# Kernel tuning notes

Measured on AMD Instinct MI355X. Metric: run time of the kernel, lower is better.

## Reference

```python
"""Hybrid chunk-causal streaming encoder block.

Inputs:  x (BATCH, SEQ, D_MODEL) float32; positions (BATCH, SEQ) int32 absolute stream frame indices.
Per layer l:
  h   = RMSNorm(x)
  cols = h @ W_in   (one combined input projection, columns partitioned among MLA, GLA and branch gates)
  y_A = multi-head latent attention (low-rank q / kv latents, decoupled rotary key), block-causal over CHUNK-frame chunks
  y_B = gated linear attention (low-rank data-dependent decay), chunk-level forward recurrence
  x   = x + W_out( sigmoid(c_A) * (y_A W_A) + sigmoid(c_B) * (y_B W_B) )
  x   = x + PEER(RMSNorm(x))   product-key retrieval over PEER_NKEYS**2 single-neuron experts
Output: RMSNorm_final(x), shape (BATCH, SEQ, D_MODEL).
"""
import jax
import jax.numpy as jnp
from jax import lax
import numpy as np

D_MODEL = 1024
BATCH = 2
SEQ = 8192
DEPTH = 1

CHUNK = 64
Q_BLOCK = 128
EPS = 1e-6
ROPE_THETA = 10000.0

MLA_HEADS = 8
MLA_Q_RANK = 384
MLA_KV_RANK = 256
MLA_NOPE = 64
MLA_ROPE = 32
MLA_V = 64

GLA_HEADS = 4
GLA_DK = 64
GLA_DV = 128
GLA_GATE_RANK = 16
GLA_TAU = 16.0

N_BRANCH = 2

PEER_HEADS = 8
PEER_NKEYS = 128
PEER_HALF = 128
PEER_TOPK = 16
PEER_BLOCK = 128
PEER_EXPERTS = PEER_NKEYS * PEER_NKEYS

IN_SIZES = (MLA_Q_RANK, MLA_KV_RANK, MLA_ROPE, GLA_HEADS * GLA_DK, GLA_HEADS * GLA_DK, GLA_HEADS * GLA_DV, GLA_GATE_RANK, GLA_HEADS * GLA_DV, N_BRANCH * D_MODEL)
IN_WIDTH = sum(IN_SIZES)


def _split_points():
    return [int(s) for s in np.cumsum(IN_SIZES)[:-1]]


def rms_norm(x, g):
    xf = x.astype(jnp.float32)
    y = xf * lax.rsqrt(jnp.mean(xf * xf, axis=-1, keepdims=True) + EPS)
    return (y * g.astype(jnp.float32)).astype(x.dtype)


def apply_rope(x, positions):
    half = x.shape[-1] // 2
    inv_freq = ROPE_THETA ** (-jnp.arange(half, dtype=jnp.float32) / half)
    ang = positions.astype(jnp.float32)[:, :, None, None] * inv_freq
    cos, sin = jnp.cos(ang), jnp.sin(ang)
    xf = x.astype(jnp.float32)
    x1, x2 = xf[..., :half], xf[..., half:]
    return jnp.concatenate([x1 * cos - x2 * sin, x2 * cos + x1 * sin], axis=-1).astype(x.dtype)


def mla_attention(q_lat, kv_lat, k_rope, positions, g_q, w_qb, g_kv, w_kvb):
    B, S, _ = q_lat.shape
    H = MLA_HEADS
    dqk = MLA_NOPE + MLA_ROPE
    q = (rms_norm(q_lat, g_q) @ w_qb).reshape(B, S, H, dqk)
    q = jnp.concatenate([q[..., :MLA_NOPE], apply_rope(q[..., MLA_NOPE:], positions)], axis=-1)
    kv = (rms_norm(kv_lat, g_kv) @ w_kvb).reshape(B, S, H, MLA_NOPE + MLA_V)
    k_nope, v = kv[..., :MLA_NOPE], kv[..., MLA_NOPE:]
    k_pe = apply_rope(k_rope[:, :, None, :], positions)
    k = jnp.concatenate([k_nope, jnp.broadcast_to(k_pe, (B, S, H, MLA_ROPE))], axis=-1)
    scale = dqk ** -0.5
    nb = S // Q_BLOCK
    qb = q.reshape(B, nb, Q_BLOCK, H, dqk).transpose(1, 0, 2, 3, 4)
    key_chunk = jnp.arange(S) // CHUNK

    def block(args):
        qi, i = args
        q_chunk = (i * Q_BLOCK + jnp.arange(Q_BLOCK)) // CHUNK
        s = jnp.einsum('bqhd,bkhd->bhqk', qi, k, preferred_element_type=jnp.float32) * scale
        mask = key_chunk[None, :] <= q_chunk[:, None]
        s = jnp.where(mask[None, None], s, -1e30)
        p = jax.nn.softmax(s, axis=-1)
        return jnp.einsum('bhqk,bkhd->bqhd', p.astype(v.dtype), v)

    out = lax.map(block, (qb, jnp.arange(nb)))
    return out.transpose(1, 0, 2, 3, 4).reshape(B, S, H * MLA_V)


def gla_mixer(q, k, v, gate_lr, out_gate, w_a2, b_a2, g_gn):
    B, S, _ = q.shape
    H, dk, dv = GLA_HEADS, GLA_DK, GLA_DV
    nc = S // CHUNK
    f32 = jnp.float32
    qc = q.astype(f32).reshape(B, nc, CHUNK, H, dk) * (dk ** -0.5)
    kc = k.astype(f32).reshape(B, nc, CHUNK, H, dk)
    vc = v.astype(f32).reshape(B, nc, CHUNK, H, dv)
    log_a = jax.nn.log_sigmoid((gate_lr @ w_a2 + b_a2).astype(f32)) / GLA_TAU
    log_a = log_a.reshape(B, nc, CHUNK, H, dk)
    cum = jnp.cumsum(log_a, axis=2)
    cum_last = cum[:, :, -1]
    k_dec = kc * jnp.exp(cum_last[:, :, None] - cum)
    d_state = jnp.einsum('bclhk,bclhv->bchkv', k_dec, vc)
    chunk_decay = jnp.exp(cum_last)

    def step(state, inp):
        dec, ds = inp
        new = dec[..., None] * state + ds
        return new, new

    s0 = jnp.zeros((B, H, dk, dv), f32)
    _, states = lax.scan(step, s0, (chunk_decay.transpose(1, 0, 2, 3), d_state.transpose(1, 0, 2, 3, 4)))
    o = jnp.einsum('bclhk,cbhkv->bclhv', qc, states)
    o = o * lax.rsqrt(jnp.mean(o * o, axis=-1, keepdims=True) + EPS) * g_gn.astype(f32)
    o = o.reshape(B, S, H * dv) * jax.nn.silu(out_gate.astype(f32))
    return o.astype(q.dtype)


def peer_ffn(h, w_q, sub_keys, u_tab, v_tab):
    B, S, D = h.shape
    T = B * S
    PH, K = PEER_HEADS, PEER_TOPK
    hf = h.reshape(T, D)
    q = (hf @ w_q).reshape(T, PH, 2, PEER_HALF)
    scores = jnp.einsum('thpd,hpnd->thpn', q, sub_keys, preferred_element_type=jnp.float32)
    s, idx = lax.top_k(scores, K)
    cand = (s[:, :, 0, :, None] + s[:, :, 1, None, :]).reshape(T, PH, K * K)
    cand_idx = (idx[:, :, 0, :, None] * PEER_NKEYS + idx[:, :, 1, None, :]).reshape(T, PH, K * K)
    best, pos = lax.top_k(cand, K)
    expert = jnp.take_along_axis(cand_idx, pos, axis=-1)
    gate = jax.nn.softmax(best, axis=-1)
    nb = T // PEER_BLOCK

    def block(args):
        xb, eb, gb = args
        u = jnp.take(u_tab, eb, axis=0)
        a = jax.nn.gelu(jnp.einsum('td,thkd->thk', xb, u, preferred_element_type=jnp.float32), approximate=False)
        c = (a * gb).astype(h.dtype)
        return jnp.einsum('thk,thkd->td', c, jnp.take(v_tab, eb, axis=0))

    y = lax.map(block, (hf.reshape(nb, PEER_BLOCK, D), expert.reshape(nb, PEER_BLOCK, PH, K), gate.reshape(nb, PEER_BLOCK, PH, K)))
    return y.reshape(B, S, D)


def setup_inputs(seed: int = 0) -> dict:
    key = jax.random.key(seed)
    ks = jax.random.split(key, 24)
    L, D = DEPTH, D_MODEL
    f32 = jnp.float32

    def nrm(k, shape, fan_in):
        return jax.random.normal(k, shape, f32) * (fan_in ** -0.5)

    def gain(k, shape):
        return 1.0 + 0.01 * jax.random.normal(k, shape, f32)

    x = jax.random.normal(ks[0], (BATCH, SEQ, D), f32)
    offset = jax.random.randint(ks[1], (BATCH, 1), 0, 4096, dtype=jnp.int32)
    positions = offset + jnp.arange(SEQ, dtype=jnp.int32)[None, :]
    return {
        'x': x,
        'positions': positions,
        'g_mix': gain(ks[2], (L, D)),
        'w_in': nrm(ks[3], (L, D, IN_WIDTH), D),
        'g_q_lat': gain(ks[4], (L, MLA_Q_RANK)),
        'w_qb': nrm(ks[5], (L, MLA_Q_RANK, MLA_HEADS * (MLA_NOPE + MLA_ROPE)), MLA_Q_RANK),
        'g_kv_lat': gain(ks[6], (L, MLA_KV_RANK)),
        'w_kvb': nrm(ks[7], (L, MLA_KV_RANK, MLA_HEADS * (MLA_NOPE + MLA_V)), MLA_KV_RANK),
        'w_a2': nrm(ks[8], (L, GLA_GATE_RANK, GLA_HEADS * GLA_DK), GLA_GATE_RANK),
        'b_a2': 0.1 * jax.random.normal(ks[9], (L, GLA_HEADS * GLA_DK), f32),
        'g_gla': gain(ks[10], (L, GLA_HEADS, GLA_DV)),
        'w_branch_a': nrm(ks[11], (L, MLA_HEADS * MLA_V, D), MLA_HEADS * MLA_V),
        'w_branch_b': nrm(ks[12], (L, GLA_HEADS * GLA_DV, D), GLA_HEADS * GLA_DV),
        'w_out': nrm(ks[13], (L, D, D), D),
        'g_ffn': gain(ks[14], (L, D)),
        'w_peer_q': nrm(ks[15], (L, D, PEER_HEADS * 2 * PEER_HALF), D),
        'peer_sub_keys': nrm(ks[16], (L, PEER_HEADS, 2, PEER_NKEYS, PEER_HALF), PEER_HALF),
        'peer_u': nrm(ks[17], (L, PEER_EXPERTS, D), D),
        'peer_v': nrm(ks[18], (L, PEER_EXPERTS, D), PEER_HEADS * PEER_TOPK),
        'g_final': gain(ks[19], (D,)),
    }


def reference(x, positions, g_mix, w_in, g_q_lat, w_qb, g_kv_lat, w_kvb, w_a2, b_a2, g_gla, w_branch_a, w_branch_b, w_out, g_ffn, w_peer_q, peer_sub_keys, peer_u, peer_v, g_final):
    B, S, D = x.shape
    pts = _split_points()
    for l in range(DEPTH):
        h = rms_norm(x, g_mix[l])
        proj = h @ w_in[l]
        q_lat, kv_lat, k_rope, gq, gk, gv, g_lr, g_out, br = jnp.split(proj, pts, axis=-1)
        y_a = mla_attention(q_lat, kv_lat, k_rope, positions, g_q_lat[l], w_qb[l], g_kv_lat[l], w_kvb[l])
        y_b = gla_mixer(gq, gk, gv, g_lr, g_out, w_a2[l], b_a2[l], g_gla[l])
        gates = jax.nn.sigmoid(br.astype(jnp.float32)).reshape(B, S, N_BRANCH, D)
        merged = gates[:, :, 0] * (y_a @ w_branch_a[l]) + gates[:, :, 1] * (y_b @ w_branch_b[l])
        x = x + merged.astype(x.dtype) @ w_out[l]
        x = x + peer_ffn(rms_norm(x, g_ffn[l]), w_peer_q[l], peer_sub_keys[l], peer_u[l], peer_v[l])
    return rms_norm(x, g_final)
```

## Files before the change

### kernel.hip

```cpp
#include <hip/hip_runtime.h>
#include <cstdio>
#include <cstdint>
#include <cstring>
#include <math.h>

#ifndef MK_N_LAUNCHES
#define MK_N_LAUNCHES 1
#endif
constexpr int N_PHASES = 13;

typedef unsigned short bf16_t;
constexpr int SEQ = 8192, DM = 1024, M_ = 16384, NCH = 128;
constexpr float EPS = 1e-6f;
constexpr int PB_LD = 2816, PA_LD = 1536;
constexpr int PB_BR = 0, PB_GOUT = 2048, PB_GQ = 2560;
constexpr int PA_GV = 0, PA_GK = 512, PA_QLAT = 768, PA_KVLAT = 1152, PA_KROPE = 1408, PA_GLR = 1440;
constexpr int NPROJ = 4352;
constexpr float CQ = 0.10206207261596577f * 1.4426950408889634f;

constexpr size_t MiB = 1u << 20;
constexpr size_t WS_CTL = 0, CTL_ZERO_BYTES = 256 * 1024;
constexpr size_t WS_SSQ = 1 * MiB, WS_SSKV = WS_SSQ + 65536, WS_SSX1 = WS_SSKV + 65536, WS_SS2 = WS_SSX1 + 65536, WS_C128 = WS_SS2 + 65536  , WS_CB = 136 * MiB  , WS_ZP = 56 * MiB  , WS_COS = 2 * MiB, WS_SIN = 3 * MiB;
constexpr size_t WS_DECAY = 1 * MiB + 512 * 1024;
constexpr size_t WS_WIN = 4 * MiB, WS_WQB = 13 * MiB, WS_WKVB = 14 * MiB, WS_WA = 15 * MiB, WS_WB = 16 * MiB, WS_WOUT = 17 * MiB, WS_WPQ = 19 * MiB, WS_KEYS = 23 * MiB;
// ... 395 lines not shown
    if (even) { MASKT(pB0, pB1, NT - 1); partialSM(pB0, pB1, m_reg, mnB, alB); __syncthreads(); RESC(alB);
        finishSM(pB0, pB1, alB, l_reg, pa0, pa1, pa2, pa3); SBAR(); pv_tile<1>(o, vb0, pa0, pa1, pa2, pa3); }
    SBAR(); SEAM_K0();
    if (hi == 0) li_l[r32] = l_reg; asm volatile("s_waitcnt lgkmcnt(0)" ::: "memory");
    float rli[16];
#pragma unroll
    for (int r = 0; r < 16; ++r) rli[r] = __builtin_amdgcn_rcpf(li_l[crow(r, hi)]);
    bf16_t* Ow = cur.O + (size_t)(wid * QBLK) * OS;
#pragma unroll
    for (int r = 0; r < 16; ++r) { const int orow = crow(r, hi);
#pragma unroll
        for (int d0 = 0; d0 < 2; ++d0) { const float v = o[d0][r] * rli[r];
            const float vn = __shfl_xor(v, 1);
            if ((r32 & 1) == 0) *(unsigned*)(Ow + (size_t)orow * OS + d0 * 32 + r32) = cvtpk(v, vn); } }
    __syncthreads();
#undef RESC
#undef KBASE
#undef MASKT
#undef SEAM_K0
#undef HALF_STEP
}


__device__ __forceinline__ void partialSM_rel(f32x16& p0, f32x16& p1, float& m_ref, f32x16& negm, float& alpha) {
    float pmax = p0[0]; for (int r = 1; r < 16; ++r) pmax = fmaxf(pmax, p0[r]); for (int r = 0; r < 16; ++r) pmax = fmaxf(pmax, p1[r]);
    { auto rr = __builtin_amdgcn_permlane32_swap(__float_as_uint(pmax), __float_as_uint(pmax), false, false);
      pmax = fmaxf(__uint_as_float(rr[0]), __uint_as_float(rr[1])); }
    if (__builtin_expect(__all(pmax <= THR), 1)) { alpha = 1.f; }
    else { const float d = fmaxf(pmax, 0.f); alpha = __builtin_amdgcn_exp2f(-d); m_ref += d;
        for (int r = 0; r < 16; ++r) { p0[r] -= d; p1[r] -= d; }
        for (int r = 0; r < 16; ++r) negm[r] = -m_ref; asm volatile("" : "+v"(negm)); }
    for (int r = 0; r < 16; ++r) p0[r] = __builtin_amdgcn_exp2f(p0[r]);
}
constexpr int D_V = 0, D_K = 4 * SHM_V, D_WS = D_K + 3 * SHM_K, D_BYTES = D_WS + NW * 64 * 4;
__device__ __forceinline__ void qkt_rt(f32x16& p0, f32x16& p1, const char* Kslot, int r32, int hi, const bf16x8* qr, const f32x16& negm) {
    p0 = negm; p1 = negm;
#pragma unroll
    for (int d0 = 0; d0 < 6; ++d0) { const char* a = Kslot + KSWZ(r32, (d0 * 16 + hi * 8) * 2);
        bf16x8 b0 = *reinterpret_cast<const bf16x8*>(a);
        bf16x8 b1 = *reinterpret_cast<const bf16x8*>(a + 32 * 256);
        p0 = __builtin_amdgcn_mfma_f32_32x32x16_bf16(b0, qr[d0], p0, 0, 0, 0);
        p1 = __builtin_amdgcn_mfma_f32_32x32x16_bf16(b1, qr[d0], p1, 0, 0, 0); }
}
__device__ __forceinline__ void attn_block_dma(const BlockRef& cur, char* lds) {
    typedef __attribute__((address_space(3))) unsigned lds_u32;
    const int tid = threadIdx.x, wid = __builtin_amdgcn_readfirstlane(tid >> 6), lane = tid & 63, r32 = lane & 31, hi = lane >> 5;
    const int NT = (cur.P0 + QB - 1) / KVBLK + 1;
    const int qlo = cur.P0 + wid * QBLK, qvis = qlo | 63;
    float* ws = (float*)(lds + D_WS) + wid * 64; float* li_l = ws, * al_l = ws + 32;
    float m_reg = 0.f, l_reg = 0; f32x16 o[2] = {}; f32x16 negm = {}; asm volatile("" : "+v"(negm));
    const int vb0 = (int)(uintptr_t)(lds + D_V) + v_rd_base(lane);
    const bf16_t* ksrc[2]; int kstep[2];
#pragma unroll
    for (int j = 0; j < 2; ++j) { const int row = 4 * (2 * wid + j) + (lane >> 4), chunk = (lane & 15) ^ (row & 15);
        if (chunk >= 8 && chunk < 12) { ksrc[j] = cur.KPE + (size_t)row * 32 + (chunk - 8) * 8; kstep[j] = KVBLK * 32; }
        else { ksrc[j] = cur.K + (size_t)row * KS + (chunk < 8 ? chunk * 8 : 0); kstep[j] = KVBLK * KS; } }
    const bf16_t* vsrc; { const int kk = wid * 8 + ((lane & 31) >> 2), k = (kk & ~0xC) | ((kk & 4) << 1) | ((kk & 8) >> 1); vsrc = cur.V + (size_t)k * VS + (lane >> 5) * 32 + (lane & 3) * 8; }
#define DMA_TILE(t) do { const int ks_ = (t) % 3, vs_ = (t) & 3; \
        __builtin_amdgcn_global_load_lds((const unsigned*)(ksrc[0] + (size_t)(t) * kstep[0]), (lds_u32*)(lds + D_K + ks_ * SHM_K + (2 * wid) * 1024), 16, 0, 0); \
        __builtin_amdgcn_global_load_lds((const unsigned*)(ksrc[1] + (size_t)(t) * kstep[1]), (lds_u32*)(lds + D_K + ks_ * SHM_K + (2 * wid + 1) * 1024), 16, 0, 0); \
        __builtin_amdgcn_global_load_lds((const unsigned*)(vsrc + (size_t)(t) * KVBLK * VS), (lds_u32*)(lds + D_V + vs_ * SHM_V + wid * 1024), 16, 0, 0); } while (0)
#define WAITV(n) asm volatile("s_waitcnt vmcnt(" #n ")" ::: "memory")
#define BAR() do { asm volatile("s_waitcnt lgkmcnt(0)" ::: "memory"); __builtin_amdgcn_s_barrier(); asm volatile("" ::: "memory"); SBAR(); } while (0)
#define RESC(a) do { if (__any((a) < 1.f)) { if (hi == 0) al_l[r32] = (a); asm volatile("s_waitcnt lgkmcnt(0)" ::: "memory");              \
                     for (int d_ = 0; d_ < 2; ++d_) for (int r = 0; r < 16; ++r) o[d_][r] *= al_l[crow(r, hi)]; } } while (0)
#define MASKT(P0_, P1_, t) do { if (__builtin_amdgcn_readfirstlane((int)((t) * KVBLK > qvis))) { const float NEG_ = -__builtin_inff(); _Pragma("unroll") for (int r = 0; r < 16; ++r) { P0_[r] = NEG_; P1_[r] = NEG_; } asm volatile("" : "+v"(P0_), "+v"(P1_)); } } while (0)
    bf16x8 qr[6];
#pragma unroll
    for (int d0 = 0; d0 < 6; ++d0) qr[d0] = load8(cur.Q + (size_t)(wid * QBLK + r32) * QS + d0 * 16 + hi * 8);
    asm volatile("s_waitcnt vmcnt(0)" ::: "memory");
    DMA_TILE(0); DMA_TILE(1);
    WAITV(3); BAR();
    f32x16 pA0, pA1, pB0, pB1; float mnA, mnB, alA, alB; bf16x8 pa0, pa1, pa2, pa3;
    DMA_TILE(2);
    qkt_rt(pA0, pA1, lds + D_K, r32, hi, qr, negm);
    MASKT(pA0, pA1, 0); partialSM_rel(pA0, pA1, m_reg, negm, alA);
    WAITV(3); BAR();
#define STEP(PX0, PX1, mnX, alX, PY0, PY1, alY, t) do { \
        if ((t) + 2 < NT) DMA_TILE((t) + 2); \
        SBAR(); qkt_rt(PX0, PX1, lds + D_K + ((t) % 3) * SHM_K, r32, hi, qr, negm); \
        finishSM(PY0, PY1, alY, l_reg, pa0, pa1, pa2, pa3); SBAR(); \
        pv_tile<0>(o, vb0 + (((t) - 1) & 3) * SHM_V, pa0, pa1, pa2, pa3); MASKT(PX0, PX1, (t)); partialSM_rel(PX0, PX1, m_reg, negm, alX); \
        if ((t) + 2 < NT) { WAITV(3); } else { WAITV(0); } BAR(); \
        RESC(alX); } while (0)
    for (int t = 1; t + 1 < NT; t += 2) {
        STEP(pB0, pB1, mnB, alB, pA0, pA1, alA, t);
        STEP(pA0, pA1, mnA, alA, pB0, pB1, alB, t + 1);
    }
    SBAR(); qkt_rt(pB0, pB1, lds + D_K + ((NT - 1) % 3) * SHM_K, r32, hi, qr, negm);
    finishSM(pA0, pA1, alA, l_reg, pa0, pa1, pa2, pa3); SBAR();
    pv_tile<0>(o, vb0 + ((NT - 2) & 3) * SHM_V, pa0, pa1, pa2, pa3);
    MASKT(pB0, pB1, NT - 1); partialSM_rel(pB0, pB1, m_reg, negm, alB); RESC(alB);
    finishSM(pB0, pB1, alB, l_reg, pa0, pa1, pa2, pa3); SBAR(); pv_tile<0>(o, vb0 + ((NT - 1) & 3) * SHM_V, pa0, pa1, pa2, pa3);
    if (hi == 0) li_l[r32] = l_reg; asm volatile("s_waitcnt lgkmcnt(0)" ::: "memory");
    float rli[16];
#pragma unroll
    for (int r = 0; r < 16; ++r) rli[r] = __builtin_amdgcn_rcpf(li_l[crow(r, hi)]);
    bf16_t* Ow = cur.O + (size_t)(wid * QBLK) * OS;
#pragma unroll
    for (int r = 0; r < 16; ++r) { const int orow = crow(r, hi);
#pragma unroll
        for (int d0 = 0; d0 < 2; ++d0) { const float v = o[d0][r] * rli[r];
            const float vn = __shfl_xor(v, 1);
            if ((r32 & 1) == 0) *(unsigned*)(Ow + (size_t)orow * OS + d0 * 32 + r32) = cvtpk(v, vn); } }
    asm volatile("s_waitcnt vmcnt(0)" ::: "memory");
    __syncthreads();
#undef DMA_TILE
#undef WAITV
#undef BAR
#undef RESC
#undef MASKT
#undef STEP
}
#undef ROWK
#undef ROWV
#undef VMW
#undef VMWN
#undef SLOAD_H
#undef SWRITE_HK
#undef SWRITE_HV
#undef SWRITE_H
#undef KSWZ
#undef SBAR
}

namespace gla {
// ... 39 lines not shown
    }
    nloc = mine > 0u ? mine : 1u; nx = cnt > 0u ? cnt : 1u;
}
__device__ __forceinline__ void xcd_barrier(const XcdBarrier& b) {
    asm volatile("s_waitcnt vmcnt(0)" ::: "memory");
    __syncthreads();
    if (threadIdx.x == 0) {
        unsigned* bar = b.bar;
        __builtin_amdgcn_s_waitcnt(0);
        unsigned nloc = b.st[0], nx = b.st[1];
        if (nloc == 0u) { xcd_barrier_complete(bar, b.x, nloc, nx); b.st[0] = nloc; b.st[1] = nx; }
        const unsigned old = xb_add(&bar[XB_XSUB(b.x)], 1u);
        const unsigned gen = old / nloc;
        if (old + 1u == (gen + 1u) * nloc) {
            __builtin_amdgcn_fence(__ATOMIC_RELEASE, "agent");
            asm volatile("s_waitcnt vmcnt(0)" ::: "memory");
            const unsigned og = xb_add(&bar[XB_TOP], 1u);
            const unsigned tg = og / nx;
            if (og + 1u == (tg + 1u) * nx) xb_add(&bar[XB_TOPGEN], 1u);
            else XB_SPIN(xb_ld(&bar[XB_TOPGEN]) == tg, bar);
            __builtin_amdgcn_fence(__ATOMIC_ACQUIRE, "agent");
            xb_add(&bar[XB_XGEN(b.x)], 1u);
            asm volatile("s_waitcnt vmcnt(0)" ::: "memory");
        } else {
            XB_SPIN(xb_ld(&bar[XB_XGEN(b.x)]) == gen, bar);
            __builtin_amdgcn_fence(__ATOMIC_ACQUIRE, "agent");
            asm volatile("s_waitcnt vmcnt(0)" ::: "memory");
        }
    }
    __syncthreads();
}

constexpr int NWAVES = 8;
constexpr int RING_BYTES = 131072, LDSCTL_OFF = RING_BYTES, MISC_OFF = LDSCTL_OFF + 320, LDS_BYTES = 147456;
constexpr int CW_BAR = 4096;
constexpr int CW_QCTR = 16384;

struct Args { const void* in[20]; float* out; unsigned char* ws; int ph_lo, ph_hi; };

__device__ __forceinline__ int win_srccol(int n) {
    if (n < 2048) return 2224 + n;
    if (n < 2560) return 1712 + (n - 2048);
    if (n < 2816) return 672 + (n - 2560);
    if (n < 3328) return 1184 + (n - 2816);
    if (n < 3584) return 928 + (n - 3328);
    if (n < 3968) return 0 + (n - 3584);
    if (n < 4224) return 384 + (n - 3968);
    if (n < 4256) return 640 + (n - 4224);
    if (n < 4272) return 1696 + (n - 4256);
    return -1;
}
__device__ __forceinline__ void transpose_item(const float* __restrict__ W, int K, int Nsrc, bf16_t* __restrict__ WT, int Nout, const float* __restrict__ kscale, bool winperm, float* scr, int item, int lane) {
    const int nblk = Nout / 32, kb = item / nblk, nb = item % nblk, k0 = 64 * kb, n0 = 32 * nb;
    const int n = n0 + (lane & 31); const int sc = winperm ? win_srccol(n) : n;
    float tv[32];
#pragma unroll
    for (int i = 0; i < 32; ++i) { const int kk = 2 * i + (lane >> 5); tv[i] = (sc >= 0) ? W[(size_t)(k0 + kk) * Nsrc + sc] : 0.f; }
#pragma unroll
    for (int i = 0; i < 32; ++i) { const int kk = 2 * i + (lane >> 5); float v = tv[i]; if (kscale) v *= kscale[k0 + kk]; scr[kk * 33 + (lane & 31)] = v; }
    asm volatile("s_waitcnt lgkmcnt(0)" ::: "memory");
    const int c = lane & 7;
#pragma unroll
    for (int j = 0; j < 4; ++j) { const int nn = (lane >> 3) + 8 * j; const float* s = scr + (8 * c) * 33 + nn;
        u32x4 o; o.x = pk2(s[0 * 33], s[1 * 33]); o.y = pk2(s[2 * 33], s[3 * 33]); o.z = pk2(s[4 * 33], s[5 * 33]); o.w = pk2(s[6 * 33], s[7 * 33]);
        *(u32x4*)(WT + (size_t)(n0 + nn) * K + k0 + 8 * c) = o; }
    asm volatile("s_waitcnt lgkmcnt(0)" ::: "memory");
}
// ... 18 lines not shown
        for (int o = 1; o < 64; o <<= 1) mx = fmaxf(mx, __shfl_xor(mx, o));
        mx = fmaxf(mx, 1e-30f);
        const float inv = 127.f / mx;
        u32x4 w;
#pragma unroll
        for (int j = 0; j < 4; ++j) { unsigned b = 0;
#pragma unroll
            for (int e = 0; e < 4; ++e) { const int q = (int)rintf(v[rr][j][e] * inv) + OFFS; b |= ((unsigned)q & 0xffu) << (8 * e); }
            w[j] = b; }
        *(u32x4*)(qt + (size_t)(lane >> 3) * (16384 * 128) + (size_t)(row0 + rr) * 128 + 16 * (lane & 7)) = w;
        if (lane == 0) sc[row0 + rr] = mx * (1.f / 127.f);
    }
}
typedef __bf16 bf2_t __attribute__((ext_vector_type(2)));
__device__ __forceinline__ float dot2_bf16(unsigned a, unsigned b, float acc) { return __builtin_amdgcn_fdot2_f32_bf16(__builtin_bit_cast(bf2_t, a), __builtin_bit_cast(bf2_t, b), acc, false); }
__global__ void __launch_bounds__(NWAVES * 64, 2) fwd(Args args) {
    extern __shared__ __attribute__((aligned(16))) unsigned char lds[];
    const int tid = threadIdx.x, lane = tid & 63, wave = __builtin_amdgcn_readfirstlane(tid >> 6);
    const int G = gridDim.x; int vcu; { const int bx = blockIdx.x; vcu = (G % 8 == 0) ? (bx % 8) * (G / 8) + bx / 8 : bx; }
    const int gw = vcu * NWAVES + wave, NGW = G * NWAVES, gtid = vcu * 512 + tid, NT = G * 512;
    unsigned char* ws = args.ws;
    const float* x = (const float*)args.in[0]; const int* positions = (const int*)args.in[1];
    const float* g_mix = (const float*)args.in[2]; const float* w_in = (const float*)args.in[3]; const float* g_q_lat = (const float*)args.in[4]; const float* w_qb = (const float*)args.in[5];
    const float* g_kv_lat = (const float*)args.in[6]; const float* w_kvb = (const float*)args.in[7]; const float* w_a2 = (const float*)args.in[8]; const float* b_a2 = (const float*)args.in[9];
    const float* g_gla = (const float*)args.in[10]; const float* w_branch_a = (const float*)args.in[11]; const float* w_branch_b = (const float*)args.in[12]; const float* w_out = (const float*)args.in[13];
    const float* g_ffn = (const float*)args.in[14]; const float* w_peer_q = (const float*)args.in[15]; const float* sub_keys = (const float*)args.in[16]; const float* peer_u = (const float*)args.in[17];
    const float* peer_v = (const float*)args.in[18]; const float* g_final = (const float*)args.in[19];
    float* out = args.out;
    float* SSQ = (float*)(ws + WS_SSQ); float* SSKV = (float*)(ws + WS_SSKV); float* SSX1 = (float*)(ws + WS_SSX1); float* COS = (float*)(ws + WS_COS); float* SIN = (float*)(ws + WS_SIN);
    float* DECAY = (float*)(ws + WS_DECAY);
    bf16_t* WIN = (bf16_t*)(ws + WS_WIN); bf16_t* WQB = (bf16_t*)(ws + WS_WQB); bf16_t* WKVB = (bf16_t*)(ws + WS_WKVB); bf16_t* WA = (bf16_t*)(ws + WS_WA); bf16_t* WB = (bf16_t*)(ws + WS_WB);
    bf16_t* WOUT = (bf16_t*)(ws + WS_WOUT); bf16_t* WPQ = (bf16_t*)(ws + WS_WPQ); bf16_t* KEYS = (bf16_t*)(ws + WS_KEYS);
    bf16_t* PROJB = (bf16_t*)(ws + WS_PROJB); bf16_t* PROJA = (bf16_t*)(ws + WS_PROJA); bf16_t* XN = (bf16_t*)(ws + WS_XN);
    bf16_t* Q = (bf16_t*)(ws + WS_Q); bf16_t* K = (bf16_t*)(ws + WS_K); bf16_t* KPE = (bf16_t*)(ws + WS_KPE); float* DST = out; bf16_t* V = (bf16_t*)((unsigned char*)out + 32 * MiB);
    bf16_t* YA = (bf16_t*)(ws + WS_YA); bf16_t* YB = (bf16_t*)(ws + WS_YB); bf16_t* MERGED = (bf16_t*)(ws + WS_MERGED); bf16_t* X1B = (bf16_t*)(ws + WS_X1B); bf16_t* QP = (bf16_t*)(ws + WS_QP);
    int* EIDX = (int*)(ws + WS_EIDX); float* EGATE = (float*)(ws + WS_EGATE); unsigned char* UT = ws + WS_UT; unsigned char* VT = ws + WS_VT; float* SU = (float*)(ws + WS_SU); float* SV = (float*)(ws + WS_SV); float* SS2 = (float*)(ws + WS_SS2); float* ZP = (float*)(ws + WS_ZP); float* CS = (float*)(ws + WS_C128); signed char* CQ = (signed char*)(ws + WS_CB);

    for (int u = tid; u < (LDS_BYTES - LDSCTL_OFF) / 4; u += NWAVES * 64) ((unsigned*)(lds + LDSCTL_OFF))[u] = 0u;
    __syncthreads();
    XcdBarrier bar; bar.bar = (unsigned*)(ws + WS_CTL) + CW_BAR; bar.x = 0; bar.st = nullptr;
    if (MK_N_LAUNCHES == 1) bar = xcd_barrier_post((unsigned*)(ws + WS_CTL) + CW_BAR, (volatile LAS unsigned*)(lds + MISC_OFF) + 8);
    const int ph_lo_ = args.ph_lo, ph_hi_ = args.ph_hi;
#define IN(k) (ph_lo_ <= (k) && (k) < ph_hi_)
#define SEAM(k) do { if (MK_N_LAUNCHES == 1) { if (IN(k) && IN((k) + 1)) xcd_barrier(bar); } } while (0)
    PG8_LAS unsigned char* ring = (PG8_LAS unsigned char*)lds;

    if (IN(0)) {
        for (int i = gtid; i < 4 * M_; i += NT) SSQ[i] = 0.f;
        float* scr = (float*)(lds + wave * 16384);
        constexpr int I_WIN = 16 * (NPROJ / 32), I_QB = 6 * 24, I_KVB = 4 * 32, I_A = 8 * 32, I_OUT = 16 * 32, I_PQ = 16 * 64;
        constexpr int NITEMS = I_WIN + I_QB + I_KVB + 2 * I_A + I_OUT + I_PQ;
        for (int it = gw; it < NITEMS; it += NGW) {
            int r = it;
            if (r < I_WIN) { transpose_item(w_in, 1024, 4272, WIN, NPROJ, nullptr, true, scr, r, lane); continue; } r -= I_WIN;
            if (r < I_QB) { transpose_item(w_qb, 384, 768, WQB, 768, g_q_lat, false, scr, r, lane); continue; } r -= I_QB;
            if (r < I_KVB) { transpose_item(w_kvb, 256, 1024, WKVB, 1024, g_kv_lat, false, scr, r, lane); continue; } r -= I_KVB;
            if (r < I_A) { transpose_item(w_branch_a, 512, 1024, WA, 1024, nullptr, false, scr, r, lane); continue; } r -= I_A;
            if (r < I_A) { transpose_item(w_branch_b, 512, 1024, WB, 1024, nullptr, false, scr, r, lane); continue; } r -= I_A;
            if (r < I_OUT) { transpose_item(w_out, 1024, 1024, WOUT, 1024, nullptr, false, scr, r, lane); continue; } r -= I_OUT;
            transpose_item(w_peer_q, 1024, 2048, WPQ, 2048, g_ffn, false, scr, r, lane);
        }
        for (int i = gtid; i < 16 * 128 * 128; i += NT) KEYS[i] = f2bf(sub_keys[i]);
        for (int i = gtid; i < M_ * 16; i += NT) { const int m = i >> 4, f = i & 15;
            const double inv = pow(10000.0, -(double)f / 16.0); const double ang = (double)positions[m] * inv;
            COS[i] = (float)cos(ang); SIN[i] = (float)sin(ang); }
        for (int row = gw * 2; row < M_; row += NGW * 2) {
            f32x4 v[2][4];
// ... 60 lines not shown
#pragma unroll
                        for (int d = 1; d < 64; d <<= 1) { const float t = __shfl_up(v, d); v += (lane >= d) ? t : 0.f; }
                        const float cl = __builtin_bit_cast(float, __builtin_amdgcn_readlane(__builtin_bit_cast(int, v), 63));
                        const unsigned gw_ = gkv[j >> 1]; const float gk = (j & 1) ? __uint_as_float(gw_ & 0xffff0000u) : __uint_as_float(gw_ << 16);
                        kdv[j] = gk * expf(cl - v);
                        if (lane == 0) DECAY[((size_t)bc * 4 + h) * 64 + k0 + j] = expf(cl); }
                    u32x4 w; w.x = pk2(kdv[0], kdv[1]); w.y = pk2(kdv[2], kdv[3]); w.z = pk2(kdv[4], kdv[5]); w.w = pk2(kdv[6], kdv[7]);
                    *(u32x4*)(kdt + gla::t_st<2>(lane, k0)) = w;
                }
                __syncthreads();
                {
                    const int kt = wave >> 2, vt = wave & 3; gla::f32x16 acc = {};
                    gla::s16x4 al[4], ah[4], bl[4], bh[4];
                    const int abase = tbase + kt * 512, bbase = tbase + vt * 512;
#define GLA_KS(ks) do { GLA_TRRD(al[ks], abase, 16384 + gla::t_rd_off<2>(0, ks, 0)); GLA_TRRD(ah[ks], abase, 16384 + gla::t_rd_off<2>(0, ks, 1)); GLA_TRRD(bl[ks], bbase, gla::t_rd_off<4>(0, ks, 0)); GLA_TRRD(bh[ks], bbase, gla::t_rd_off<4>(0, ks, 1)); } while (0)
                    GLA_KS(0); GLA_KS(1); GLA_KS(2); GLA_KS(3);
#undef GLA_KS
                    asm volatile("s_waitcnt lgkmcnt(0)" ::: "memory"); __builtin_amdgcn_sched_barrier(0);
#pragma unroll
                    for (int ks = 0; ks < 4; ++ks) acc = __builtin_amdgcn_mfma_f32_32x32x16_bf16((gla::bf16x8){al[ks][0], al[ks][1], al[ks][2], al[ks][3], ah[ks][0], ah[ks][1], ah[ks][2], ah[ks][3]},
                                                                                                 (gla::bf16x8){bl[ks][0], bl[ks][1], bl[ks][2], bl[ks][3], bh[ks][0], bh[ks][1], bh[ks][2], bh[ks][3]}, acc, 0, 0, 0);
                    float* dp = DST + (((size_t)bc * 4 + h) * 64 + kt * 32) * 128 + vt * 32 + r32;
#pragma unroll
                    for (int r = 0; r < 16; ++r) dp[(size_t)gla::crow(r, hi5) * 128] = acc[r];
                }
                __syncthreads();
            }
        }
    }
    SEAM(2);
    if (IN(3)) {
        if (tid < 256) for (int i = vcu * 256 + tid; i < 65536; i += G * 256) {
            const int v = i & 127, k = (i >> 7) & 63, h = (i >> 13) & 3, b = i >> 15; float s = 0.f;
            float* dp = DST + (((size_t)b * NCH * 4 + h) * 64 + k) * 128 + v; const float* gp = DECAY + ((size_t)b * NCH * 4 + h) * 64 + k;
            float d[8], g[8], dn[8], gn[8];
#pragma unroll
            for (int j = 0; j < 8; ++j) { d[j] = dp[(size_t)j * 32768]; g[j] = gp[(size_t)j * 256]; }
            for (int c0 = 0; c0 < NCH; c0 += 8) {
                const int cn = (c0 + 8 < NCH) ? c0 + 8 : c0;
#pragma unroll
                for (int j = 0; j < 8; ++j) { dn[j] = dp[(size_t)(cn + j) * 32768]; gn[j] = gp[(size_t)(cn + j) * 256]; }
#pragma unroll
                for (int j = 0; j < 8; ++j) { s = g[j] * s + d[j]; d[j] = s; }
#pragma unroll
                for (int j = 0; j < 8; ++j) dp[(size_t)(c0 + j) * 32768] = d[j];
#pragma unroll
                for (int j = 0; j < 8; ++j) { d[j] = dn[j]; g[j] = gn[j]; } } }
        __syncthreads();
        {
            for (int pr = vcu; pr < 256; pr += G) {
                const int bh = pr >> 4, s16 = pr & 15, b = bh >> 3, h = bh & 7;
                att::BlockRef r0, r1;
                const bf16_t* Kh = K + (size_t)b * SEQ * att::KS + h * 96; const bf16_t* Vh = V + (size_t)b * SEQ * att::VS + h * 64;
                const int qb0 = 31 - s16, qb1 = s16;
                r0.Q = Q + ((size_t)b * SEQ + qb0 * 256) * att::QS + h * 96; r0.O = YA + ((size_t)b * SEQ + qb0 * 256) * att::OS + h * 64; r0.K = Kh; r0.KPE = KPE + (size_t)b * SEQ * 32; r0.V = Vh; r0.P0 = qb0 * 256;
                r1.Q = Q + ((size_t)b * SEQ + qb1 * 256) * att::QS + h * 96; r1.O = YA + ((size_t)b * SEQ + qb1 * 256) * att::OS + h * 64; r1.K = Kh; r1.KPE = KPE + (size_t)b * SEQ * 32; r1.V = Vh; r1.P0 = qb1 * 256;
                att::attn_block_dma(r0, (char*)lds);
                att::attn_block_dma(r1, (char*)lds);
            }
        }
    }
    SEAM(3);
    if (IN(4)) {
        const int r32 = lane & 31, hi5 = lane >> 5;
        unsigned char* stt = lds; float* part = (float*)(lds + 16384);
        const int lt = wave >> 2, vt = wave & 3;
        const int bbase = (int)(uintptr_t)lds + gla::t_rd_base(lane) + vt * 512;
        for (int unit = vcu; unit < 2 * NCH * 4; unit += G) {
            const int h = unit & 3, bc = unit >> 2, t0 = bc * 64;
            {   const int sr = tid >> 4, ch = tid & 15; const float* sp = DST + ((size_t)bc * 4 + h) * 64 * 128;
#pragma unroll
                for (int rr = 0; rr < 2; ++rr) { const int row = sr + 32 * rr; const f32x4 a = *(const f32x4*)(sp + row * 128 + ch * 8), b = *(const f32x4*)(sp + row * 128 + ch * 8 + 4);
                    u32x4 w; w.x = pk2(a[0], a[1]); w.y = pk2(a[2], a[3]); w.z = pk2(b[0], b[1]); w.w = pk2(b[2], b[3]);
                    *(u32x4*)(stt + gla::t_st<4>(row, ch * 8)) = w; } }
            gla::bf16x8 qa[4];
            { const bf16_t* qrow = PROJB + (size_t)(t0 + lt * 32 + r32) * PB_LD + PB_GQ + h * 64 + hi5 * 8;
#pragma unroll
              for (int ks = 0; ks < 4; ++ks) qa[ks] = *(const gla::bf16x8*)(qrow + ks * 16); }
            __syncthreads();
            gla::f32x16 acc = {};
            { gla::s16x4 bl[4], bh[4];
#define GLA_KS(ks) do { GLA_TRRD(bl[ks], bbase, gla::t_rd_off<4>(0, ks, 0)); GLA_TRRD(bh[ks], bbase, gla::t_rd_off<4>(0, ks, 1)); } while (0)
              GLA_KS(0); GLA_KS(1); GLA_KS(2); GLA_KS(3);
#undef GLA_KS
              asm volatile("s_waitcnt lgkmcnt(0)" ::: "memory"); __builtin_amdgcn_sched_barrier(0);
#pragma unroll
              for (int ks = 0; ks < 4; ++ks) acc = __builtin_amdgcn_mfma_f32_32x32x16_bf16(qa[ks], (gla::bf16x8){bl[ks][0], bl[ks][1], bl[ks][2], bl[ks][3], bh[ks][0], bh[ks][1], bh[ks][2], bh[ks][3]}, acc, 0, 0, 0); }
            float rs[16];
#pragma unroll
            for (int r = 0; r < 16; ++r) { acc[r] *= 0.125f; float s2 = acc[r] * acc[r];
                s2 += __builtin_bit_cast(float, __builtin_amdgcn_update_dpp(0, __builtin_bit_cast(int, s2), 0x128, 0xf, 0xf, false));
                s2 += __builtin_bit_cast(float, __builtin_amdgcn_update_dpp(0, __builtin_bit_cast(int, s2), 0x124, 0xf, 0xf, false));
                s2 += __builtin_bit_cast(float, __builtin_amdgcn_update_dpp(0, __builtin_bit_cast(int, s2), 0x122, 0xf, 0xf, false));
                s2 += __builtin_bit_cast(float, __builtin_amdgcn_update_dpp(0, __builtin_bit_cast(int, s2), 0x121, 0xf, 0xf, false));
                s2 += __shfl_xor(s2, 16); rs[r] = s2; }
            if (r32 == 0) {
#pragma unroll
                for (int r = 0; r < 16; ++r) part[(lt * 32 + gla::crow(r, hi5)) * 4 + vt] = rs[r]; }
            __syncthreads();
#pragma unroll
            for (int r = 0; r < 16; ++r) { const int l = lt * 32 + gla::crow(r, hi5); const f32x4 pp = *(const f32x4*)(part + l * 4);
                const float rn = rsqrtf(((pp[0] + pp[1]) + (pp[2] + pp[3])) * (1.f / 128.f) + EPS);
                const int v = vt * 32 + r32; const float go = bf2f(PROJB[(size_t)(t0 + l) * PB_LD + PB_GOUT + h * 128 + v]);
                const float silu = go * __builtin_amdgcn_rcpf(1.f + __expf(-go));
                YB[(size_t)(t0 + l) * 512 + h * 128 + v] = f2bf(acc[r] * rn * g_gla[h * 128 + v] * silu); }
            __syncthreads();
        }
// ... 290 lines not shown
```

Baseline: 1.294 ms.

## Stage MLA Q fragments in LDS, split PV reads, store GLA states as bf16

The attention block now parks its Q fragments in a per-wave LDS region instead of holding six bf16x8 values in registers, and rereads them on every QK^T step. This frees VGPRs at the cost of extra LDS traffic. The PV step is split so the transposed V reads are issued before the softmax finish, letting LDS latency overlap with the exp work, and the V address swizzle is simplified to match. Separately, the GLA chunk-state scan writes bf16 states to a new buffer, so the following phase copies them straight into LDS without converting from fp32, halving that traffic. The LDS control offsets move to make room for the Q region.

```diff
diff --git a/kernel.hip b/kernel.hip
--- a/kernel.hip
+++ b/kernel.hip
@@ -451,15 +451,39 @@
         for (int r = 0; r < 16; ++r) negm[r] = -m_ref; asm volatile("" : "+v"(negm)); }
     for (int r = 0; r < 16; ++r) p0[r] = __builtin_amdgcn_exp2f(p0[r]);
 }
-constexpr int D_V = 0, D_K = 4 * SHM_V, D_WS = D_K + 3 * SHM_K, D_BYTES = D_WS + NW * 64 * 4;
-__device__ __forceinline__ void qkt_rt(f32x16& p0, f32x16& p1, const char* Kslot, int r32, int hi, const bf16x8* qr, const f32x16& negm) {
+
+__device__ __forceinline__ void finishSM_direct(f32x16& p0, f32x16& p1, float alpha, float& l_reg, bf16x8& pa0, bf16x8& pa1, bf16x8& pa2, bf16x8& pa3) {
+    for (int r = 0; r < 16; ++r) p1[r] = __builtin_amdgcn_exp2f(p1[r]);
+    float ps = 0; for (int r = 0; r < 16; ++r) ps += p0[r]; for (int r = 0; r < 16; ++r) ps += p1[r];
+    { auto rr = __builtin_amdgcn_permlane32_swap(__float_as_uint(ps), __float_as_uint(ps), false, false);
+      ps = __uint_as_float(rr[0]) + __uint_as_float(rr[1]); }
+    l_reg = l_reg * alpha + ps;
+#define PK8(P, B_, OUT) do { u32x4 w = {cvtpk(P[B_+0], P[B_+1]), cvtpk(P[B_+2], P[B_+3]), cvtpk(P[B_+4], P[B_+5]), cvtpk(P[B_+6], P[B_+7])}; OUT = *reinterpret_cast<bf16x8*>(&w); } while (0)
+    PK8(p0, 0, pa0); PK8(p0, 8, pa1); PK8(p1, 0, pa2); PK8(p1, 8, pa3);
+#undef PK8
+}
+
+#define TRRD2(dst, vb, off) asm volatile("ds_read_b64_tr_b16 %0, %1 offset:%2" : "=&v"(dst) : "v"(vb), "i"(off) : "memory")
+struct VFrag { s16x4 l0, l1, l2, l3, h0, h1, h2, h3; };
+__device__ __forceinline__ void pv_issue(VFrag& f, int vb, int d0off) {
+    if (d0off == 0) { TRRD2(f.l0, vb, 0); TRRD2(f.h0, vb, 1024); TRRD2(f.l1, vb, 2048); TRRD2(f.h1, vb, 3072); TRRD2(f.l2, vb, 4096); TRRD2(f.h2, vb, 5120); TRRD2(f.l3, vb, 6144); TRRD2(f.h3, vb, 7168); }
+    else { TRRD2(f.l0, vb, 512); TRRD2(f.h0, vb, 1536); TRRD2(f.l1, vb, 2560); TRRD2(f.h1, vb, 3584); TRRD2(f.l2, vb, 4608); TRRD2(f.h2, vb, 5632); TRRD2(f.l3, vb, 6656); TRRD2(f.h3, vb, 7680); }
+}
+#define VF8(f, k) (bf16x8){f.l##k[0], f.l##k[1], f.l##k[2], f.l##k[3], f.h##k[0], f.h##k[1], f.h##k[2], f.h##k[3]}
+__device__ __forceinline__ void pv_mma(f32x16& o, const VFrag& f, bf16x8 pa0, bf16x8 pa1, bf16x8 pa2, bf16x8 pa3) {
+    o = __builtin_amdgcn_mfma_f32_32x32x16_bf16(pa0, VF8(f, 0), o, 0, 0, 0); o = __builtin_amdgcn_mfma_f32_32x32x16_bf16(pa1, VF8(f, 1), o, 0, 0, 0);
+    o = __builtin_amdgcn_mfma_f32_32x32x16_bf16(pa2, VF8(f, 2), o, 0, 0, 0); o = __builtin_amdgcn_mfma_f32_32x32x16_bf16(pa3, VF8(f, 3), o, 0, 0, 0);
+}
+constexpr int D_V = 0, D_K = 4 * SHM_V, D_WS = D_K + 3 * SHM_K, D_Q = D_WS + NW * 64 * 4, D_BYTES = D_Q + NW * 6144;
+__device__ __forceinline__ void qkt_rt(f32x16& p0, f32x16& p1, const char* Kslot, int r32, int hi, const char* qfr  , const f32x16& negm) {
     p0 = negm; p1 = negm;
 #pragma unroll
     for (int d0 = 0; d0 < 6; ++d0) { const char* a = Kslot + KSWZ(r32, (d0 * 16 + hi * 8) * 2);
         bf16x8 b0 = *reinterpret_cast<const bf16x8*>(a);
         bf16x8 b1 = *reinterpret_cast<const bf16x8*>(a + 32 * 256);
-        p0 = __builtin_amdgcn_mfma_f32_32x32x16_bf16(b0, qr[d0], p0, 0, 0, 0);
-        p1 = __builtin_amdgcn_mfma_f32_32x32x16_bf16(b1, qr[d0], p1, 0, 0, 0); }
+        const bf16x8 q = *reinterpret_cast<const bf16x8*>(qfr + d0 * 1024);
+        p0 = __builtin_amdgcn_mfma_f32_32x32x16_bf16(b0, q, p0, 0, 0, 0);
+        p1 = __builtin_amdgcn_mfma_f32_32x32x16_bf16(b1, q, p1, 0, 0, 0); }
 }
 __device__ __forceinline__ void attn_block_dma(const BlockRef& cur, char* lds) {
     typedef __attribute__((address_space(3))) unsigned lds_u32;
@@ -474,7 +498,7 @@
     for (int j = 0; j < 2; ++j) { const int row = 4 * (2 * wid + j) + (lane >> 4), chunk = (lane & 15) ^ (row & 15);
         if (chunk >= 8 && chunk < 12) { ksrc[j] = cur.KPE + (size_t)row * 32 + (chunk - 8) * 8; kstep[j] = KVBLK * 32; }
         else { ksrc[j] = cur.K + (size_t)row * KS + (chunk < 8 ? chunk * 8 : 0); kstep[j] = KVBLK * KS; } }
-    const bf16_t* vsrc; { const int kk = wid * 8 + ((lane & 31) >> 2), k = (kk & ~0xC) | ((kk & 4) << 1) | ((kk & 8) >> 1); vsrc = cur.V + (size_t)k * VS + (lane >> 5) * 32 + (lane & 3) * 8; }
+    const bf16_t* vsrc; { const int k = wid * 8 + ((lane & 31) >> 2); vsrc = cur.V + (size_t)k * VS + (lane >> 5) * 32 + (lane & 3) * 8; }
 #define DMA_TILE(t) do { const int ks_ = (t) % 3, vs_ = (t) & 3; \
         __builtin_amdgcn_global_load_lds((const unsigned*)(ksrc[0] + (size_t)(t) * kstep[0]), (lds_u32*)(lds + D_K + ks_ * SHM_K + (2 * wid) * 1024), 16, 0, 0); \
         __builtin_amdgcn_global_load_lds((const unsigned*)(ksrc[1] + (size_t)(t) * kstep[1]), (lds_u32*)(lds + D_K + ks_ * SHM_K + (2 * wid + 1) * 1024), 16, 0, 0); \
@@ -484,33 +508,38 @@
 #define RESC(a) do { if (__any((a) < 1.f)) { if (hi == 0) al_l[r32] = (a); asm volatile("s_waitcnt lgkmcnt(0)" ::: "memory");              \
                      for (int d_ = 0; d_ < 2; ++d_) for (int r = 0; r < 16; ++r) o[d_][r] *= al_l[crow(r, hi)]; } } while (0)
 #define MASKT(P0_, P1_, t) do { if (__builtin_amdgcn_readfirstlane((int)((t) * KVBLK > qvis))) { const float NEG_ = -__builtin_inff(); _Pragma("unroll") for (int r = 0; r < 16; ++r) { P0_[r] = NEG_; P1_[r] = NEG_; } asm volatile("" : "+v"(P0_), "+v"(P1_)); } } while (0)
-    bf16x8 qr[6];
-#pragma unroll
-    for (int d0 = 0; d0 < 6; ++d0) qr[d0] = load8(cur.Q + (size_t)(wid * QBLK + r32) * QS + d0 * 16 + hi * 8);
-    asm volatile("s_waitcnt vmcnt(0)" ::: "memory");
+    char* qfr = lds + D_Q + wid * 6144 + lane * 16;
+    { bf16x8 qr[6];
+#pragma unroll
+      for (int d0 = 0; d0 < 6; ++d0) qr[d0] = load8(cur.Q + (size_t)(wid * QBLK + r32) * QS + d0 * 16 + hi * 8);
+#pragma unroll
+      for (int d0 = 0; d0 < 6; ++d0) *reinterpret_cast<bf16x8*>(qfr + d0 * 1024) = qr[d0]; }
+    asm volatile("s_waitcnt vmcnt(0) lgkmcnt(0)" ::: "memory");
     DMA_TILE(0); DMA_TILE(1);
     WAITV(3); BAR();
     f32x16 pA0, pA1, pB0, pB1; float mnA, mnB, alA, alB; bf16x8 pa0, pa1, pa2, pa3;
     DMA_TILE(2);
-    qkt_rt(pA0, pA1, lds + D_K, r32, hi, qr, negm);
+    qkt_rt(pA0, pA1, lds + D_K, r32, hi, qfr, negm);
     MASKT(pA0, pA1, 0); partialSM_rel(pA0, pA1, m_reg, negm, alA);
     WAITV(3); BAR();
 #define STEP(PX0, PX1, mnX, alX, PY0, PY1, alY, t) do { \
         if ((t) + 2 < NT) DMA_TILE((t) + 2); \
-        SBAR(); qkt_rt(PX0, PX1, lds + D_K + ((t) % 3) * SHM_K, r32, hi, qr, negm); \
-        finishSM(PY0, PY1, alY, l_reg, pa0, pa1, pa2, pa3); SBAR(); \
-        pv_tile<0>(o, vb0 + (((t) - 1) & 3) * SHM_V, pa0, pa1, pa2, pa3); MASKT(PX0, PX1, (t)); partialSM_rel(PX0, PX1, m_reg, negm, alX); \
+        SBAR(); { VFrag f0_, f1_; const int vb_ = vb0 + (((t) - 1) & 3) * SHM_V; \
+        qkt_rt(PX0, PX1, lds + D_K + ((t) % 3) * SHM_K, r32, hi, qfr, negm); SBAR(); pv_issue(f0_, vb_, 0); pv_issue(f1_, vb_, 512);     \
+        finishSM_direct(PY0, PY1, alY, l_reg, pa0, pa1, pa2, pa3); SBAR(); \
+        asm volatile("s_waitcnt lgkmcnt(0)" ::: "memory"); SBAR(); pv_mma(o[0], f0_, pa0, pa1, pa2, pa3); pv_mma(o[1], f1_, pa0, pa1, pa2, pa3); } \
+        MASKT(PX0, PX1, (t)); partialSM_rel(PX0, PX1, m_reg, negm, alX); \
         if ((t) + 2 < NT) { WAITV(3); } else { WAITV(0); } BAR(); \
         RESC(alX); } while (0)
     for (int t = 1; t + 1 < NT; t += 2) {
         STEP(pB0, pB1, mnB, alB, pA0, pA1, alA, t);
         STEP(pA0, pA1, mnA, alA, pB0, pB1, alB, t + 1);
     }
-    SBAR(); qkt_rt(pB0, pB1, lds + D_K + ((NT - 1) % 3) * SHM_K, r32, hi, qr, negm);
-    finishSM(pA0, pA1, alA, l_reg, pa0, pa1, pa2, pa3); SBAR();
+    SBAR(); qkt_rt(pB0, pB1, lds + D_K + ((NT - 1) % 3) * SHM_K, r32, hi, qfr, negm);
+    finishSM_direct(pA0, pA1, alA, l_reg, pa0, pa1, pa2, pa3); SBAR();
     pv_tile<0>(o, vb0 + ((NT - 2) & 3) * SHM_V, pa0, pa1, pa2, pa3);
     MASKT(pB0, pB1, NT - 1); partialSM_rel(pB0, pB1, m_reg, negm, alB); RESC(alB);
-    finishSM(pB0, pB1, alB, l_reg, pa0, pa1, pa2, pa3); SBAR(); pv_tile<0>(o, vb0 + ((NT - 1) & 3) * SHM_V, pa0, pa1, pa2, pa3);
+    finishSM_direct(pB0, pB1, alB, l_reg, pa0, pa1, pa2, pa3); SBAR(); pv_tile<0>(o, vb0 + ((NT - 1) & 3) * SHM_V, pa0, pa1, pa2, pa3);
     if (hi == 0) li_l[r32] = l_reg; asm volatile("s_waitcnt lgkmcnt(0)" ::: "memory");
     float rli[16];
 #pragma unroll
@@ -616,7 +645,7 @@
 }
 
 constexpr int NWAVES = 8;
-constexpr int RING_BYTES = 131072, LDSCTL_OFF = RING_BYTES, MISC_OFF = LDSCTL_OFF + 320, LDS_BYTES = 147456;
+constexpr int RING_BYTES = 131072, LDS_BYTES = 147456, LDSCTL_OFF = LDS_BYTES - 1024, MISC_OFF = LDSCTL_OFF + 320;
 constexpr int CW_BAR = 4096;
 constexpr int CW_QCTR = 16384;
 
@@ -701,7 +730,7 @@
     bf16_t* WIN = (bf16_t*)(ws + WS_WIN); bf16_t* WQB = (bf16_t*)(ws + WS_WQB); bf16_t* WKVB = (bf16_t*)(ws + WS_WKVB); bf16_t* WA = (bf16_t*)(ws + WS_WA); bf16_t* WB = (bf16_t*)(ws + WS_WB);
     bf16_t* WOUT = (bf16_t*)(ws + WS_WOUT); bf16_t* WPQ = (bf16_t*)(ws + WS_WPQ); bf16_t* KEYS = (bf16_t*)(ws + WS_KEYS);
     bf16_t* PROJB = (bf16_t*)(ws + WS_PROJB); bf16_t* PROJA = (bf16_t*)(ws + WS_PROJA); bf16_t* XN = (bf16_t*)(ws + WS_XN);
-    bf16_t* Q = (bf16_t*)(ws + WS_Q); bf16_t* K = (bf16_t*)(ws + WS_K); bf16_t* KPE = (bf16_t*)(ws + WS_KPE); float* DST = out; bf16_t* V = (bf16_t*)((unsigned char*)out + 32 * MiB);
+    bf16_t* Q = (bf16_t*)(ws + WS_Q); bf16_t* K = (bf16_t*)(ws + WS_K); bf16_t* KPE = (bf16_t*)(ws + WS_KPE); float* DST = out; bf16_t* V = (bf16_t*)((unsigned char*)out + 32 * MiB); bf16_t* STB = (bf16_t*)((unsigned char*)out + 48 * MiB);
     bf16_t* YA = (bf16_t*)(ws + WS_YA); bf16_t* YB = (bf16_t*)(ws + WS_YB); bf16_t* MERGED = (bf16_t*)(ws + WS_MERGED); bf16_t* X1B = (bf16_t*)(ws + WS_X1B); bf16_t* QP = (bf16_t*)(ws + WS_QP);
     int* EIDX = (int*)(ws + WS_EIDX); float* EGATE = (float*)(ws + WS_EGATE); unsigned char* UT = ws + WS_UT; unsigned char* VT = ws + WS_VT; float* SU = (float*)(ws + WS_SU); float* SV = (float*)(ws + WS_SV); float* SS2 = (float*)(ws + WS_SS2); float* ZP = (float*)(ws + WS_ZP); float* CS = (float*)(ws + WS_C128); signed char* CQ = (signed char*)(ws + WS_CB);
 
@@ -828,7 +857,8 @@
     if (IN(3)) {
         if (tid < 256) for (int i = vcu * 256 + tid; i < 65536; i += G * 256) {
             const int v = i & 127, k = (i >> 7) & 63, h = (i >> 13) & 3, b = i >> 15; float s = 0.f;
-            float* dp = DST + (((size_t)b * NCH * 4 + h) * 64 + k) * 128 + v; const float* gp = DECAY + ((size_t)b * NCH * 4 + h) * 64 + k;
+            const float* dp = DST + (((size_t)b * NCH * 4 + h) * 64 + k) * 128 + v; const float* gp = DECAY + ((size_t)b * NCH * 4 + h) * 64 + k;
+            bf16_t* sbp = STB + (((size_t)b * NCH * 4 + h) * 64 + k) * 128 + v;
             float d[8], g[8], dn[8], gn[8];
 #pragma unroll
             for (int j = 0; j < 8; ++j) { d[j] = dp[(size_t)j * 32768]; g[j] = gp[(size_t)j * 256]; }
@@ -839,7 +869,7 @@
 #pragma unroll
                 for (int j = 0; j < 8; ++j) { s = g[j] * s + d[j]; d[j] = s; }
 #pragma unroll
-                for (int j = 0; j < 8; ++j) dp[(size_t)(c0 + j) * 32768] = d[j];
+                for (int j = 0; j < 8; ++j) sbp[(size_t)(c0 + j) * 32768] = f2bf(d[j]);
 #pragma unroll
                 for (int j = 0; j < 8; ++j) { d[j] = dn[j]; g[j] = gn[j]; } } }
         __syncthreads();
@@ -864,11 +894,9 @@
         const int bbase = (int)(uintptr_t)lds + gla::t_rd_base(lane) + vt * 512;
         for (int unit = vcu; unit < 2 * NCH * 4; unit += G) {
             const int h = unit & 3, bc = unit >> 2, t0 = bc * 64;
-            {   const int sr = tid >> 4, ch = tid & 15; const float* sp = DST + ((size_t)bc * 4 + h) * 64 * 128;
-#pragma unroll
-                for (int rr = 0; rr < 2; ++rr) { const int row = sr + 32 * rr; const f32x4 a = *(const f32x4*)(sp + row * 128 + ch * 8), b = *(const f32x4*)(sp + row * 128 + ch * 8 + 4);
-                    u32x4 w; w.x = pk2(a[0], a[1]); w.y = pk2(a[2], a[3]); w.z = pk2(b[0], b[1]); w.w = pk2(b[2], b[3]);
-                    *(u32x4*)(stt + gla::t_st<4>(row, ch * 8)) = w; } }
+            {   const int sr = tid >> 4, ch = tid & 15; const bf16_t* sp = STB + ((size_t)bc * 4 + h) * 64 * 128;
+#pragma unroll
+                for (int rr = 0; rr < 2; ++rr) { const int row = sr + 32 * rr; *(u32x4*)(stt + gla::t_st<4>(row, ch * 8)) = *(const u32x4*)(sp + row * 128 + ch * 8); } }
             gla::bf16x8 qa[4];
             { const bf16_t* qrow = PROJB + (size_t)(t0 + lt * 32 + r32) * PB_LD + PB_GQ + h * 64 + hi5 * 8;
 #pragma unroll
```

After: 1.171 ms. -9.5%, faster.
